# Kernel optimization log

Hardware: AMD Instinct MI355X
Metric: run time of the kernel (lower is better)

Reference implementation:

```python
"""Hybrid bidirectional encoder layer applied to two request groups with shared weights.
Per layer: RMSNorm -> one combined input projection whose columns are split between two parallel
head groups (A: chunked spatial-gating MLP, B: mixture of dilated sliding-window attentions with ALiBi,
combined by softmax denominators) -> per-group RMSNorm -> concat -> one output projection -> residual;
RMSNorm -> 4-head cross-attention into 256 memory tokens -> residual;
RMSNorm -> gated MLP with centred depthwise conv (width 3) -> residual. Final RMSNorm.
Inputs: x_prompt (BATCH,SEQ,D_MODEL), x_sample (DEC_BATCH,DEC_SEQ,D_MODEL),
mem_prompt (BATCH,N_MEM,D_MODEL), mem_sample (DEC_BATCH,N_MEM,D_MODEL), per-layer weights stacked on a leading DEPTH axis.
Outputs: (y_prompt (BATCH,SEQ,D_MODEL), y_sample (DEC_BATCH,DEC_SEQ,D_MODEL)).
"""
import jax, jax.numpy as jnp
from jax import lax


D_MODEL = 4096
BATCH = 1
SEQ = 16384
DEPTH = 1
DEC_BATCH = 8
DEC_SEQ = 2048

HEAD_DIM = 128
A_HEADS = 16
A_WIDTH = A_HEADS * HEAD_DIM
CHUNK = 128
B_HEADS = 16
B_WIDTH = B_HEADS * HEAD_DIM
DILATION_PATTERNS = ((128, 1), (512, 4), (2048, 16))
MIX_WIDTH = A_WIDTH + B_WIDTH
IN_WIDTH = 2 * A_WIDTH + 3 * B_WIDTH
N_MEM = 256
X_HEADS = 4
X_WIDTH = X_HEADS * HEAD_DIM
D_FF = 11008
CONV_WIDTH = 3
EPS = 1e-6
NEG = -1e30


def rmsnorm(x, g):
    xf = x.astype(jnp.float32)
    y = xf * lax.rsqrt(jnp.mean(xf * xf, axis=-1, keepdims=True) + EPS)
    return (y * g.astype(jnp.float32)).astype(x.dtype)


def layernorm(x, g, b):
    xf = x.astype(jnp.float32)
    mu = jnp.mean(xf, axis=-1, keepdims=True)
    var = jnp.mean(jnp.square(xf - mu), axis=-1, keepdims=True)
    y = (xf - mu) * lax.rsqrt(var + EPS)
    return (y * g.astype(jnp.float32) + b.astype(jnp.float32)).astype(x.dtype)


def alibi_slopes(n_heads):
    return jnp.exp2(-8.0 * jnp.arange(1, n_heads + 1, dtype=jnp.float32) / n_heads)


def spatial_gating(z, ln_g, ln_b, w_s, b_s):
    u, v = jnp.split(z, 2, axis=-1)
    v = layernorm(v, ln_g, ln_b)
    B, S, _ = v.shape
    v = v.reshape(B, S // CHUNK, CHUNK, A_HEADS, HEAD_DIM)
    mixed = jnp.einsum('gts,bcsge->bctge', w_s, v) + b_s.T[None, None, :, :, None]
    return u * mixed.reshape(B, S, A_WIDTH)


def dilated_window_attention(q, k, v, slopes, window, dilation):
    B, S, H, E = q.shape
    half = (window // 2) // dilation
    blk = half
    unit = dilation * blk
    Sp = -(-S // unit) * unit
    nb = Sp // unit
    pad = ((0, 0), (0, Sp - S), (0, 0), (0, 0))

    def to_blocks(a):
        return jnp.pad(a, pad).reshape(B, nb, blk, dilation, H, E)

    def with_neighbours(a):
        ap = jnp.pad(a, ((0, 0), (1, 1)) + ((0, 0),) * (a.ndim - 2))
        return jnp.concatenate([ap[:, :-2], ap[:, 1:-1], ap[:, 2:]], axis=2)

    qb = to_blocks(q).astype(jnp.float32)
    kb = with_neighbours(to_blocks(k)).astype(jnp.float32)
    vb = with_neighbours(to_blocks(v)).astype(jnp.float32)
    valid = (jnp.arange(Sp) < S).reshape(1, nb, blk, dilation)
    kvalid = with_neighbours(valid)

    s = jnp.einsum('bnirhe,bnjrhe->bnrhij', qb, kb) * (HEAD_DIM ** -0.5)
    dist = jnp.abs(jnp.arange(3 * blk)[None, :] - blk - jnp.arange(blk)[:, None])
    bias = -slopes[:, None, None] * (dist * dilation).astype(jnp.float32)
    mask = (dist <= half)[None, None, None, None] & kvalid.transpose(0, 1, 3, 2)[:, :, :, None, None, :]
    s = jnp.where(mask, s + bias, NEG)
    m = jnp.max(s, axis=-1, keepdims=True)
    p = jnp.exp(s - m)
    den = jnp.sum(p, axis=-1, keepdims=True)
    o = jnp.einsum('bnrhij,bnjrhe->bnirhe', p / den, vb)
    lse = (m + jnp.log(den))[..., 0]
    o = o.reshape(B, Sp, H, E)[:, :S]
    lse = lse.transpose(0, 1, 4, 2, 3).reshape(B, Sp, H)[:, :S]
    return o, lse


def dilated_attention_mixture(q, k, v):
    slopes = alibi_slopes(B_HEADS)
    outs, lses = [], []
    for window, dilation in DILATION_PATTERNS:
        o, lse = dilated_window_attention(q, k, v, slopes, window, dilation)
        outs.append(o)
        lses.append(lse)
    w = jax.nn.softmax(jnp.stack(lses, axis=0), axis=0)
    o = jnp.einsum('pbsh,pbshe->bshe', w, jnp.stack(outs, axis=0))
    return o.astype(q.dtype)


def memory_cross_attention(h, mem, mem_g, w_xq, w_xkv, w_xo):
    B, S, _ = h.shape
    q = (h @ w_xq).reshape(B, S, X_HEADS, HEAD_DIM)
    kv = (rmsnorm(mem, mem_g) @ w_xkv).reshape(B, mem.shape[1], 2, X_HEADS, HEAD_DIM)
    k, v = kv[:, :, 0], kv[:, :, 1]
    s = jnp.einsum('bshe,bnhe->bhsn', q.astype(jnp.float32), k.astype(jnp.float32)) * (HEAD_DIM ** -0.5)
    p = jax.nn.softmax(s, axis=-1)
    o = jnp.einsum('bhsn,bnhe->bshe', p, v.astype(jnp.float32)).astype(h.dtype)
    return o.reshape(B, S, X_WIDTH) @ w_xo


def conv_gated_ffn(h, w_up, conv_w, conv_b, w_down):
    S = h.shape[1]
    z = h @ w_up
    r = CONV_WIDTH // 2
    zp = jnp.pad(z, ((0, 0), (r, r), (0, 0)))
    z = sum(zp[:, i:i + S] * conv_w[i] for i in range(CONV_WIDTH)) + conv_b
    gate, val = jnp.split(z, 2, axis=-1)
    return (jax.nn.silu(gate) * val) @ w_down


def encoder_layer(x, mem, norm_mix_g, w_in, sg_ln_g, sg_ln_b, sg_w, sg_b, grp_a_g, grp_b_g, w_out,
                  norm_x_g, mem_norm_g, w_xq, w_xkv, w_xo, norm_ffn_g, w_up, conv_w, conv_b, w_down):
    B, S, _ = x.shape
    h = rmsnorm(x, norm_mix_g)
    proj = h @ w_in
    za = proj[..., :2 * A_WIDTH]
    qkv = proj[..., 2 * A_WIDTH:].reshape(B, S, 3, B_HEADS, HEAD_DIM)
    a_out = spatial_gating(jax.nn.gelu(za), sg_ln_g, sg_ln_b, sg_w, sg_b)
    b_out = dilated_attention_mixture(qkv[:, :, 0], qkv[:, :, 1], qkv[:, :, 2]).reshape(B, S, B_WIDTH)
    mixed = jnp.concatenate([rmsnorm(a_out, grp_a_g), rmsnorm(b_out, grp_b_g)], axis=-1)
    x = x + mixed @ w_out
    x = x + memory_cross_attention(rmsnorm(x, norm_x_g), mem, mem_norm_g, w_xq, w_xkv, w_xo)
    x = x + conv_gated_ffn(rmsnorm(x, norm_ffn_g), w_up, conv_w, conv_b, w_down)
    return x


def setup_inputs(seed: int = 0) -> dict:
    key = jax.random.key(seed)
    ks = jax.random.split(key, 24)
    f32 = jnp.float32

    def nrm(k, shape, scale):
        return jax.random.normal(k, shape, f32) * scale

    def gain(k, shape):
        return 1.0 + 0.01 * jax.random.normal(k, shape, f32)

    L = DEPTH
    return {
        'x_prompt': nrm(ks[0], (BATCH, SEQ, D_MODEL), 1.0),
        'x_sample': nrm(ks[1], (DEC_BATCH, DEC_SEQ, D_MODEL), 1.0),
        'mem_prompt': nrm(ks[2], (BATCH, N_MEM, D_MODEL), 1.0),
        'mem_sample': nrm(ks[3], (DEC_BATCH, N_MEM, D_MODEL), 1.0),
        'norm_mix_g': gain(ks[4], (L, D_MODEL)),
        'w_in': nrm(ks[5], (L, D_MODEL, IN_WIDTH), D_MODEL ** -0.5),
        'sg_ln_g': gain(ks[6], (L, A_WIDTH)),
        'sg_ln_b': nrm(ks[7], (L, A_WIDTH), 0.01),
        'sg_w': nrm(ks[8], (L, A_HEADS, CHUNK, CHUNK), CHUNK ** -0.5),
        'sg_b': gain(ks[9], (L, A_HEADS, CHUNK)),
        'grp_a_g': gain(ks[10], (L, A_WIDTH)),
        'grp_b_g': gain(ks[11], (L, B_WIDTH)),
        'w_out': nrm(ks[12], (L, MIX_WIDTH, D_MODEL), MIX_WIDTH ** -0.5),
        'norm_x_g': gain(ks[13], (L, D_MODEL)),
        'mem_norm_g': gain(ks[14], (L, D_MODEL)),
        'w_xq': nrm(ks[15], (L, D_MODEL, X_WIDTH), D_MODEL ** -0.5),
        'w_xkv': nrm(ks[16], (L, D_MODEL, 2 * X_WIDTH), D_MODEL ** -0.5),
        'w_xo': nrm(ks[17], (L, X_WIDTH, D_MODEL), X_WIDTH ** -0.5),
        'norm_ffn_g': gain(ks[18], (L, D_MODEL)),
        'w_up': nrm(ks[19], (L, D_MODEL, 2 * D_FF), D_MODEL ** -0.5),
        'conv_w': nrm(ks[20], (L, CONV_WIDTH, 2 * D_FF), CONV_WIDTH ** -0.5),
        'conv_b': nrm(ks[21], (L, 2 * D_FF), 0.01),
        'w_down': nrm(ks[22], (L, D_FF, D_MODEL), D_FF ** -0.5),
        'final_g': gain(ks[23], (D_MODEL,)),
    }


def reference(x_prompt, x_sample, mem_prompt, mem_sample, norm_mix_g, w_in, sg_ln_g, sg_ln_b, sg_w, sg_b,
              grp_a_g, grp_b_g, w_out, norm_x_g, mem_norm_g, w_xq, w_xkv, w_xo, norm_ffn_g, w_up,
              conv_w, conv_b, w_down, final_g):
    layer_params = (norm_mix_g, w_in, sg_ln_g, sg_ln_b, sg_w, sg_b, grp_a_g, grp_b_g, w_out,
                    norm_x_g, mem_norm_g, w_xq, w_xkv, w_xo, norm_ffn_g, w_up, conv_w, conv_b, w_down)

    def run(x, mem):
        for l in range(DEPTH):
            x = encoder_layer(x, mem, *[p[l] for p in layer_params])
        return rmsnorm(x, final_g)

    y_prompt = run(x_prompt, mem_prompt)
    y_sample = run(x_sample, mem_sample)
    return (y_prompt, y_sample)
```

## Files before the change

### kernel.hip

```cpp
#include <hip/hip_runtime.h>
#include <cstdio>
#include <cstdint>
namespace pg8 {
#define PG8_LAS __attribute__((address_space(3)))
typedef unsigned short bf16_t;
typedef short bf16x8 __attribute__((ext_vector_type(8)));
typedef float f32x4 __attribute__((ext_vector_type(4)));
typedef unsigned u32x4 __attribute__((ext_vector_type(4)));
constexpr int BM = 256, BK = 64, HALF = 128, HTB = HALF * BK * 2  , STAGE_BYTES = 8 * HTB, NXCD = 8, WGM = 8;

__host__ __device__ __forceinline__ int lds_byte(int r, int c) { const int st = (r >> 4) * 2 + (c >> 5), rr = r & 15, cc = c & 31, ob = rr * 64 + cc * 2; return st * 1024 + (ob ^ (((ob >> 9) & 1) << 5)); }
__host__ __device__ __forceinline__ void stage_rc(int b, int& R, int& C) { const int st = b / 1024, sb = b % 1024, swz = sb ^ (((sb >> 9) & 1) << 5); R = (st >> 1) * 16 + swz / 64; C = (st & 1) * 32 + (swz % 64) / 2; }
__host__ __device__ __forceinline__ int perm32(int rho) { const int n = rho >> 4, i = rho & 15; return 8 * (i >> 2) + 4 * n + (i & 3); }

struct Unit { int pm, pn; };
struct Gemm { const bf16_t* A; const bf16_t* Bt; int M, N, K; };

struct StaticOrder {
    int nM, nN, nwg, G, c;
    __host__ __device__ void init(int M, int N, int G_, int c_) { nM = M / BM; nN = N / BM; nwg = nM * nN; G = G_; c = c_; }
    __host__ __device__ bool next(int i, Unit& u) const {
        const long L = (long)i * G + c; if (L >= nwg) return false;
        int wgid = (int)L; { const int q = nwg / NXCD, r = nwg % NXCD, xcd = wgid % NXCD, off = wgid / NXCD; wgid = (xcd < r ? xcd * (q + 1) : r * (q + 1) + (xcd - r) * q) + off; }
        const int nig = WGM * nN, gid = wgid / nig, fm = gid * WGM, gsz = (nM - fm) < WGM ? (nM - fm) : WGM;
// ... 72 lines not shown
        const int rowl = wr * 64 + fr, col0 = u.pn * BM + wc * 32 + 8 * fq;
        const float* bp = (u.pm < split_pm) ? base0 + (size_t)u.pm * BM * ldc : base1 + (size_t)(u.pm - split_pm) * BM * ldc;
        float* op = out + (size_t)u.pm * BM * ldc;
        f32x4 gv[2][2];
#pragma unroll
        for (int bj = 0; bj < 2; ++bj)
#pragma unroll
            for (int n = 0; n < 2; ++n) gv[bj][n] = hn ? *(const f32x4*)(g + col0 + bj * HALF + 4 * n) : (f32x4){0.f, 0.f, 0.f, 0.f};
#pragma unroll
        for (int ai = 0; ai < 2; ++ai)
#pragma unroll
            for (int m = 0; m < 4; ++m) { const int r = rowl + ai * HALF + m * 16; const size_t off = (size_t)r * ldc + col0; float sq = 0.f;
#pragma unroll
                for (int bj = 0; bj < 2; ++bj) {
                    const f32x4 x0 = *(const f32x4*)(bp + off + bj * HALF) + acc[ai][bj][m][0], x1 = *(const f32x4*)(bp + off + bj * HALF + 4) + acc[ai][bj][m][1];
                    *(f32x4*)(op + off + bj * HALF) = x0; *(f32x4*)(op + off + bj * HALF + 4) = x1;
                    sq += (x0[0] * x0[0] + x0[1] * x0[1]) + (x0[2] * x0[2] + x0[3] * x0[3]) + (x1[0] * x1[0] + x1[1] * x1[1]) + (x1[2] * x1[2] + x1[3] * x1[3]);
                    if (hn) { const f32x4 h0 = x0 * gv[bj][0], h1 = x1 * gv[bj][1];
                        u32x4 w; w.x = cvt_pk_bf16(h0[0], h0[1]); w.y = cvt_pk_bf16(h0[2], h0[3]); w.z = cvt_pk_bf16(h1[0], h1[1]); w.w = cvt_pk_bf16(h1[2], h1[3]);
                        *(u32x4*)(hn + (size_t)u.pm * BM * ldc + off + bj * HALF) = w; } }
                sq += __shfl_xor(sq, 16); sq += __shfl_xor(sq, 32);
                if (fq == 0) __hip_atomic_fetch_add(ssq + (size_t)u.pm * BM + r, sq, __ATOMIC_RELAXED, __HIP_MEMORY_SCOPE_AGENT);
                asm volatile("" ::: "memory"); }
    }
};

template <class Epi, class Sched, bool ALIGN_EPI = false, bool SP2 = false>
__device__ __forceinline__ void gemm_phase(PG8_LAS unsigned char* lds, const Gemm g, const Sched& S, const Epi& E) {
    int tid_ = threadIdx.x; asm volatile("" : "+v"(tid_));
    const int tid = tid_, wid = __builtin_amdgcn_readfirstlane(tid >> 6), lane = tid & 63, wr = wid >> 2, wc = wid & 3, fr = lane & 15, fq = lane >> 4;
    const int K = g.K, nt = K / BK;
    unsigned voffA[2], voffB[2];
#pragma unroll
    for (int i = 0; i < 2; ++i) { int R, C; stage_rc(tid * 16 + i * 8192, R, C); const int Rb = Epi::PERM ? ((R & ~31) + perm32(R & 31)) : R;
        voffA[i] = (unsigned)(R * K + C) * 2u; voffB[i] = (unsigned)(Rb * K + C) * 2u; }
    const size_t kstep = (size_t)(BK * 2);
    const size_t hstep = (size_t)HALF * K * 2;
    const size_t tstep = 2 * hstep;
    const unsigned ldsw = (unsigned)wid * 1024u;
    const int aoff = lds_byte(wr * 64 + fr, fq * 8), boff = lds_byte(wc * 32 + fr, fq * 8);
#define PG8_SA(b, h) (((b) * 2 + (h)) * HTB)
#define PG8_SB(b, h) ((4 + (b) * 2 + (h)) * HTB)
#define PG8_STAGE(bufoff, gbase, voff) do { _Pragma("unroll") for (int _i = 0; _i < 2; ++_i) \
        __builtin_amdgcn_global_load_lds((const unsigned*)((const char*)(gbase) + (voff)[_i]), (PG8_LAS unsigned*)(lds + (bufoff) + ldsw + _i * 8192), 16, 0, 0); } while (0)
#define PG8_LDA(dst, b, h) do { _Pragma("unroll") for (int m = 0; m < 4; ++m) _Pragma("unroll") for (int k = 0; k < 2; ++k) dst[m][k] = *(const PG8_LAS bf16x8*)(lds + PG8_SA(b, h) + aoff + m * 2048 + k * 1024); } while (0)
#define PG8_LDB(dst, b, h) do { _Pragma("unroll") for (int n = 0; n < 2; ++n) _Pragma("unroll") for (int k = 0; k < 2; ++k) dst[n][k] = *(const PG8_LAS bf16x8*)(lds + PG8_SB(b, h) + boff + n * 2048 + k * 1024); } while (0)
// ... 94 lines not shown
#undef PG8_WAIT_V
#undef PG8_WAIT_L
#undef PG8_BAR
#undef PG8_SCHED
}
}

constexpr int NWAVES = 8;
constexpr int DM = 4096, MTOK = 32768, MPROMPT = 16384, SEQ_S = 2048;
constexpr int HD = 128, NHEAD = 16, AWID = 2048, BWID = 2048, INW = 10240, NMEMROWS = 2304, XW = 512, XHEADS = 4, DFF = 11008;
constexpr int QOFF = 4096, KOFF = 6144, VOFF = 8192;
constexpr float EPS = 1e-6f;
constexpr float LOG2E = 1.4426950408889634f;
constexpr float QSCALE = 0.08838834764831845f * LOG2E;

constexpr size_t MiB = 1u << 20;
constexpr size_t WS_CTL = 0, CTL_ZERO_BYTES = 1 * MiB;
constexpr size_t WS_SGW = 1 * MiB;
constexpr size_t WS_WIN = 2 * MiB, WS_WOUT = 82 * MiB, WS_WXQ = 114 * MiB, WS_WXKV = 118 * MiB, WS_WXO = 126 * MiB, WS_WUP = 130 * MiB, WS_WDN = 302 * MiB;
constexpr size_t WS_HN = 388 * MiB;
constexpr size_t WS_PROJ = 644 * MiB;
constexpr size_t WS_MEMN = 1284 * MiB;
constexpr size_t WS_KVX = 1302 * MiB;
constexpr size_t WS_END = 1307 * MiB;
constexpr size_t PJ_QX = 0, PJ_OX = 32 * MiB, PJ_H2 = 64 * MiB;
constexpr size_t PJ_Z = 0, PJ_G = 368 * MiB;
constexpr size_t OUT_OP = 0, OP_STRIDE = 128 * MiB, OUT_LSE = 384 * MiB;
constexpr int CW_BAR = 4096;
constexpr int CW_SSQ1 = 16384, CW_SSQ2 = CW_SSQ1 + MTOK, CW_SSQ3 = CW_SSQ2 + MTOK;
static_assert((CW_SSQ3 + MTOK) * 4 <= (int)CTL_ZERO_BYTES, "CTL words inside the memset region");

constexpr int RING_OFF = 0, RING_BYTES = 131072;
constexpr int LDSCTL_OFF = RING_BYTES, MISC_OFF = LDSCTL_OFF + 320;
constexpr int LDS_BYTES = 147456;
constexpr int IMG_PITCH = 320;

#define GAS __attribute__((address_space(1)))
#define LAS __attribute__((address_space(3)))
typedef unsigned short bf16;
typedef unsigned v4u __attribute__((ext_vector_type(4)));
typedef unsigned v2u __attribute__((ext_vector_type(2)));
typedef float f32x4 __attribute__((ext_vector_type(4)));
typedef float f32x16 __attribute__((ext_vector_type(16)));
typedef short bf16x8 __attribute__((ext_vector_type(8)));
typedef short s16x4 __attribute__((ext_vector_type(4)));
typedef GAS unsigned gu32;
#define RLX_AGENT __ATOMIC_RELAXED, __HIP_MEMORY_SCOPE_AGENT
#define LDS_WAIT() asm volatile("s_waitcnt lgkmcnt(0)" ::: "memory")
#define VM_WAIT() asm volatile("s_waitcnt vmcnt(0)" ::: "memory")
#define SBAR() __builtin_amdgcn_sched_barrier(0)
__device__ __forceinline__ unsigned pk2(float lo, float hi) { return pg8::cvt_pk_bf16(lo, hi); }
__device__ __forceinline__ float bflo(unsigned w) { return __uint_as_float(w << 16); }
__device__ __forceinline__ float bfhi(unsigned w) { return __uint_as_float(w & 0xffff0000u); }

#define XB_TMO      128
#define XB_XCNT(j)  (256  + 64 * (j))
#define XB_XSUB(j)  (1280 + 64 * (j))
// ... 49 lines not shown
            __builtin_amdgcn_fence(__ATOMIC_ACQUIRE, "agent");
            xb_add(&bar[XB_XGEN(b.x)], 1u);
            asm volatile("s_waitcnt vmcnt(0)" ::: "memory");
        } else {
            XB_SPIN(xb_ld(&bar[XB_XGEN(b.x)]) == gen, bar);
            __builtin_amdgcn_fence(__ATOMIC_ACQUIRE, "agent");
            asm volatile("s_waitcnt vmcnt(0)" ::: "memory");
        }
    }
    __syncthreads();
}

__device__ __forceinline__ float wave_sum(float v) {
#pragma unroll
    for (int o = 1; o < 64; o <<= 1) v += __shfl_xor(v, o);
    return v;
}
__device__ __forceinline__ float half_swap_sum(float v) { const auto rr = __builtin_amdgcn_permlane32_swap(__float_as_uint(v), __float_as_uint(v), false, false); return __uint_as_float(rr[0]) + __uint_as_float(rr[1]); }
__device__ __forceinline__ float half_swap_max(float v) { const auto rr = __builtin_amdgcn_permlane32_swap(__float_as_uint(v), __float_as_uint(v), false, false); return fmaxf(__uint_as_float(rr[0]), __uint_as_float(rr[1])); }
__device__ __forceinline__ int crow(int r, int hi) { return (r & 3) + 8 * (r >> 2) + 4 * hi; }
__device__ __forceinline__ s16x4 tr_read(unsigned addr) { s16x4 r; asm volatile("ds_read_b64_tr_b16 %0, %1" : "=&v"(r) : "v"(addr) : "memory"); return r; }
#define PK8(L, H) (bf16x8){L[0], L[1], L[2], L[3], H[0], H[1], H[2], H[3]}

__device__ __forceinline__ void p0_transpose_item(const float* W, int K, int N, bf16* WT, LAS float* scr, int item, int lane) {
    const int nblk = N / 32, kb = item / nblk, nb = item % nblk, k0 = 64 * kb, n0 = 32 * nb;
#pragma unroll 8
    for (int i = 0; i < 32; ++i) { const int kk = 2 * i + (lane >> 5); scr[kk * 33 + (lane & 31)] = W[(size_t)(k0 + kk) * N + n0 + (lane & 31)]; }
    LDS_WAIT(); asm volatile("" ::: "memory");
    const int c = lane & 7;
#pragma unroll
    for (int j = 0; j < 4; ++j) { const int n = (lane >> 3) + 8 * j; const LAS float* s = scr + (8 * c) * 33 + n;
        v4u o; o.x = pk2(s[0 * 33], s[1 * 33]); o.y = pk2(s[2 * 33], s[3 * 33]); o.z = pk2(s[4 * 33], s[5 * 33]); o.w = pk2(s[6 * 33], s[7 * 33]);
        *(GAS v4u*)(WT + (size_t)(n0 + n) * K + k0 + 8 * c) = o; }
    LDS_WAIT(); asm volatile("" ::: "memory");
}
__device__ __forceinline__ void rms_row_to_bf16(const float* xrow, const float* g, bf16* orow, int lane) {
    const GAS f32x4* xr = (const GAS f32x4*)xrow + lane; const GAS f32x4* gr = (const GAS f32x4*)g + lane;
    f32x4 v[16]; float s = 0.f;
#pragma unroll
    for (int j = 0; j < 16; ++j) { v[j] = xr[64 * j]; s += (v[j].x * v[j].x + v[j].y * v[j].y) + (v[j].z * v[j].z + v[j].w * v[j].w); }
    const float rstd = 1.0f / sqrtf(wave_sum(s) * (1.f / DM) + EPS);
    GAS v2u* o8 = (GAS v2u*)orow + lane;
#pragma unroll
    for (int j = 0; j < 16; ++j) { const f32x4 gg = gr[64 * j]; v2u w; w.x = pk2(v[j].x * rstd * gg.x, v[j].y * rstd * gg.y); w.y = pk2(v[j].z * rstd * gg.z, v[j].w * rstd * gg.w); o8[64 * j] = w; }
}
__device__ __forceinline__ void rms_row_inplace(float* xrow, const float* g, int lane) {
    GAS f32x4* xr = (GAS f32x4*)xrow + lane; const GAS f32x4* gr = (const GAS f32x4*)g + lane;
    f32x4 v[16]; float s = 0.f;
#pragma unroll
    for (int j = 0; j < 16; ++j) { v[j] = xr[64 * j]; s += (v[j].x * v[j].x + v[j].y * v[j].y) + (v[j].z * v[j].z + v[j].w * v[j].w); }
    const float rstd = 1.0f / sqrtf(wave_sum(s) * (1.f / DM) + EPS);
#pragma unroll
    for (int j = 0; j < 16; ++j) { const f32x4 gg = gr[64 * j]; xr[64 * j] = v[j] * rstd * gg; }
}

template <bool DIL>
// ... 56 lines not shown
    const float inv = 1.0f / l;
#pragma unroll
    for (int d = 0; d < 4; ++d)
#pragma unroll
        for (int g4 = 0; g4 < 4; ++g4) { v2u w; w.x = pk2(o[d][4 * g4] * inv, o[d][4 * g4 + 1] * inv); w.y = pk2(o[d][4 * g4 + 2] * inv, o[d][4 * g4 + 3] * inv);
            *(GAS v2u*)(orow + 32 * d + 8 * g4 + 4 * hi) = w; }
}

struct Args { const float* in[24]; float* out; unsigned char* ws; int ph_lo, ph_hi; };
enum { I_XP = 0, I_XS, I_MEMP, I_MEMS, I_NMIXG, I_WIN, I_SGLNG, I_SGLNB, I_SGW, I_SGB, I_GAG, I_GBG, I_WOUT, I_NXG, I_MEMG, I_WXQ, I_WXKV, I_WXO, I_NFFNG, I_WUP, I_CONVW, I_CONVB, I_WDN, I_FING };

__global__ void __launch_bounds__(NWAVES * 64, 2) fwd_kernel(Args args) {
    extern __shared__ __attribute__((aligned(16))) unsigned char lds_raw[];
    LAS unsigned char* lds = (LAS unsigned char*)lds_raw;
    volatile LAS unsigned* MISC = (volatile LAS unsigned*)(lds + MISC_OFF);
    const int tid = threadIdx.x, lane = tid & 63, wave = __builtin_amdgcn_readfirstlane(tid >> 6);
    const int G = gridDim.x, gw = blockIdx.x * NWAVES + wave, NGW = G * NWAVES;
    unsigned char* ws = args.ws;
    gu32* ctl = (gu32*)(ws + WS_CTL);
    bf16* SGWB = (bf16*)(ws + WS_SGW);
    bf16* Win_t = (bf16*)(ws + WS_WIN); bf16* Wout_t = (bf16*)(ws + WS_WOUT); bf16* Wxq_t = (bf16*)(ws + WS_WXQ); bf16* Wxkv_t = (bf16*)(ws + WS_WXKV);
    bf16* Wxo_t = (bf16*)(ws + WS_WXO); bf16* Wup_t = (bf16*)(ws + WS_WUP); bf16* Wdn_t = (bf16*)(ws + WS_WDN);
    bf16* HN = (bf16*)(ws + WS_HN); bf16* PROJ = (bf16*)(ws + WS_PROJ); bf16* MEMN = (bf16*)(ws + WS_MEMN); bf16* KVX = (bf16*)(ws + WS_KVX);
    bf16* QX = (bf16*)(ws + WS_PROJ + PJ_QX); bf16* OX = (bf16*)(ws + WS_PROJ + PJ_OX); bf16* ZB = (bf16*)(ws + WS_PROJ + PJ_Z); bf16* GB = (bf16*)(ws + WS_PROJ + PJ_G);
    float* OUT = args.out;
    unsigned char* outb = (unsigned char*)args.out;
    float* LSE = (float*)(outb + OUT_LSE);
    bf16* H2 = (bf16*)(ws + WS_PROJ + PJ_H2);
    float* SSQ1 = (float*)(ws + WS_CTL) + CW_SSQ1; float* SSQ2 = (float*)(ws + WS_CTL) + CW_SSQ2; float* SSQ3 = (float*)(ws + WS_CTL) + CW_SSQ3;

    for (int u = tid; u < (LDS_BYTES - LDSCTL_OFF) / 4; u += NWAVES * 64) ((LAS unsigned*)(lds + LDSCTL_OFF))[u] = 0u;
    __syncthreads();
    XcdBarrier bar = xcd_barrier_post((unsigned*)(ctl + CW_BAR), MISC + 8);
#define GRID_BAR() xcd_barrier(bar)
    const int lo = args.ph_lo, hi_ph = args.ph_hi;
#ifdef PHMASK
#define IN(k) ((PHMASK >> (k)) & 1)
#else
#define IN(k) (lo <= (k) && (k) < hi_ph)
#endif

    if (IN(0)) {
        LAS float* scr = (LAS float*)(lds + RING_OFF + wave * 16384);
        constexpr int I_1 = (DM / 64) * (INW / 32), I_2 = (DM / 64) * (DM / 32), I_3 = (DM / 64) * (XW / 32), I_4 = (DM / 64) * (2 * XW / 32), I_5 = (XW / 64) * (DM / 32),
                      I_6 = (DM / 64) * (2 * DFF / 32), I_7 = (DFF / 64) * (DM / 32);
        constexpr int NITEMS = I_1 + I_2 + I_3 + I_4 + I_5 + I_6 + I_7;
        for (int it = gw; it < NITEMS; it += NGW) {
            int r = it;
            if (r < I_1) { p0_transpose_item(args.in[I_WIN], DM, INW, Win_t, scr, r, lane); continue; } r -= I_1;
            if (r < I_2) { p0_transpose_item(args.in[I_WOUT], DM, DM, Wout_t, scr, r, lane); continue; } r -= I_2;
            if (r < I_3) { p0_transpose_item(args.in[I_WXQ], DM, XW, Wxq_t, scr, r, lane); continue; } r -= I_3;
            if (r < I_4) { p0_transpose_item(args.in[I_WXKV], DM, 2 * XW, Wxkv_t, scr, r, lane); continue; } r -= I_4;
            if (r < I_5) { p0_transpose_item(args.in[I_WXO], XW, DM, Wxo_t, scr, r, lane); continue; } r -= I_5;
            if (r < I_6) { p0_transpose_item(args.in[I_WUP], DM, 2 * DFF, Wup_t, scr, r, lane); continue; } r -= I_6;
            p0_transpose_item(args.in[I_WDN], DFF, DM, Wdn_t, scr, r, lane);
        }
        for (int i = blockIdx.x * 512 + tid; i < NHEAD * 128 * 128 / 2; i += G * 512) { const float2 v = ((const float2*)args.in[I_SGW])[i]; ((unsigned*)SGWB)[i] = pk2(v.x, v.y); }
        for (int mrow = gw; mrow < MTOK; mrow += NGW) {
            const float* xr = mrow < MPROMPT ? args.in[I_XP] + (size_t)mrow * DM : args.in[I_XS] + (size_t)(mrow - MPROMPT) * DM;
            rms_row_to_bf16(xr, args.in[I_NMIXG], HN + (size_t)mrow * DM, lane); }
        for (int mrow = gw; mrow < NMEMROWS; mrow += NGW) {
            const float* xr = mrow < 256 ? args.in[I_MEMP] + (size_t)mrow * DM : args.in[I_MEMS] + (size_t)(mrow - 256) * DM;
            rms_row_to_bf16(xr, args.in[I_MEMG], MEMN + (size_t)mrow * DM, lane); }
        GRID_BAR();
    }

    if (IN(1)) {
        { pg8::Gemm g{HN, Win_t, MTOK, INW, DM}; pg8::StaticOrder S; S.init(MTOK, INW, G, (int)blockIdx.x);
          pg8::EpiInProj E{PROJ, INW, QSCALE};
          pg8::gemm_phase<pg8::EpiInProj, pg8::StaticOrder, true, true>(lds + RING_OFF, g, S, E); }
        { pg8::Gemm g{MEMN, Wxkv_t, NMEMROWS, 2 * XW, DM}; pg8::StaticOrder S; S.init(NMEMROWS, 2 * XW, G, (int)blockIdx.x);
          pg8::EpiBf16S E{KVX, 2 * XW, 1.0f, nullptr};
          pg8::gemm_phase<pg8::EpiBf16S, pg8::StaticOrder, true, true>(lds + RING_OFF, g, S, E); }
        GRID_BAR();
    }

    if (IN(2)) {
// ... 183 lines not shown
            f32x16 o[4];
#pragma unroll
            for (int dd = 0; dd < 4; ++dd)
#pragma unroll
                for (int i = 0; i < 16; ++i) o[dd][i] = 0.f;
            float m = -1e30f, l = 0.f;
            for (int kt = 0; kt < 8; ++kt) {
                const bf16* kp = KVX + (size_t)(mrow0 + 32 * kt + c) * (2 * XW) + xh * HD + 8 * hi;
                const bf16* vp = KVX + (size_t)(mrow0 + 32 * kt + (lane >> 4)) * (2 * XW) + XW + xh * HD + 8 * (lane & 15);
                attn_tile<false>(o, m, l, qf, kp, vp, (size_t)4 * 2 * XW, img, 0.f, lane, 0);
            }
            attn_store(o, l, OX + (size_t)(R + c) * XW + xh * HD, hi);
        }
        GRID_BAR();
    }
    if (IN(8)) {
        pg8::Gemm g{OX, Wxo_t, MTOK, DM, XW}; pg8::StaticOrder S; S.init(MTOK, DM, G, (int)blockIdx.x);
        pg8::EpiResNorm E{OUT, OUT, 1 << 30, OUT, DM, HN, args.in[I_NFFNG], SSQ2};
        pg8::gemm_phase<pg8::EpiResNorm, pg8::StaticOrder, true, true>(lds + RING_OFF, g, S, E);
        GRID_BAR();
    }
    if (IN(10)) {
        const float* cw = args.in[I_CONVW]; const float* cb = args.in[I_CONVB];
#pragma unroll
        for (int ch = 0; ch < 4; ++ch) {
            const int p_lo = 32 * ch - (ch == 1 ? 1 : 0), np = 32 + (ch < 2 ? 1 : 0), zrow0 = p_lo * 256, r0 = 8192 * ch;
            { pg8::Gemm g{HN + (size_t)zrow0 * DM, Wup_t, np * 256, 2 * DFF, DM}; pg8::StaticOrder S; S.init(np * 256, 2 * DFF, G, (int)blockIdx.x);
              pg8::EpiBf16S E{ZB, 2 * DFF, 1.0f, SSQ2 + zrow0};
              pg8::gemm_phase<pg8::EpiBf16S, pg8::StaticOrder, true, true>(lds + RING_OFF, g, S, E); }
            GRID_BAR();
            { constexpr int NCC = DFF / 8, NRB = 8192 / 16;
              for (int item = blockIdx.x * 512 + tid; item < NCC * NRB; item += G * 512) {
                  const int cc = item % NCC, rb = item / NCC, col = 8 * cc, t0 = r0 + 16 * rb;
                  float wg[3][8], wv[3][8], bg[8], bvv[8];
#pragma unroll
                  for (int k = 0; k < 3; ++k)
#pragma unroll
                      for (int j = 0; j < 8; ++j) { wg[k][j] = cw[k * (2 * DFF) + col + j]; wv[k][j] = cw[k * (2 * DFF) + DFF + col + j]; }
#pragma unroll
                  for (int j = 0; j < 8; ++j) { bg[j] = cb[col + j]; bvv[j] = cb[DFF + col + j]; }
                  const bf16* zbase = ZB + (size_t)(t0 - zrow0) * (2 * DFF) + col;
                  v4u gp, gc, gn, vp, vc, vn;
                  const bool first_has_prev = (t0 < MPROMPT) ? (t0 != 0) : ((t0 & (SEQ_S - 1)) != 0);
                  if (first_has_prev) { gp = *(const GAS v4u*)(zbase - (size_t)(2 * DFF)); vp = *(const GAS v4u*)(zbase - (size_t)(2 * DFF) + DFF); } else { gp = (v4u){0u, 0u, 0u, 0u}; vp = gp; }
                  gc = *(const GAS v4u*)(zbase); vc = *(const GAS v4u*)(zbase + DFF);
                  for (int rr = 0; rr < 16; ++rr) { const int t = t0 + rr;
                      const bool has_next = (t < MPROMPT) ? (t != MPROMPT - 1) : ((t & (SEQ_S - 1)) != SEQ_S - 1);
                      if (has_next) { gn = *(const GAS v4u*)(zbase + (size_t)(rr + 1) * (2 * DFF)); vn = *(const GAS v4u*)(zbase + (size_t)(rr + 1) * (2 * DFF) + DFF); } else { gn = (v4u){0u, 0u, 0u, 0u}; vn = gn; }
                      float og[8];
#define CG(j, P, C, N, VP, VC, VN, SEL) { const float zg = SEL(P) * wg[0][j] + SEL(C) * wg[1][j] + SEL(N) * wg[2][j] + bg[j]; const float zv = SEL(VP) * wv[0][j] + SEL(VC) * wv[1][j] + SEL(VN) * wv[2][j] + bvv[j]; \
                          og[j] = zg * __builtin_amdgcn_rcpf(1.0f + __builtin_amdgcn_exp2f(-LOG2E * zg)) * zv; }
                      CG(0, gp.x, gc.x, gn.x, vp.x, vc.x, vn.x, bflo) CG(1, gp.x, gc.x, gn.x, vp.x, vc.x, vn.x, bfhi)
                      CG(2, gp.y, gc.y, gn.y, vp.y, vc.y, vn.y, bflo) CG(3, gp.y, gc.y, gn.y, vp.y, vc.y, vn.y, bfhi)
                      CG(4, gp.z, gc.z, gn.z, vp.z, vc.z, vn.z, bflo) CG(5, gp.z, gc.z, gn.z, vp.z, vc.z, vn.z, bfhi)
                      CG(6, gp.w, gc.w, gn.w, vp.w, vc.w, vn.w, bflo) CG(7, gp.w, gc.w, gn.w, vp.w, vc.w, vn.w, bfhi)
#undef CG
                      v4u o; o.x = pk2(og[0], og[1]); o.y = pk2(og[2], og[3]); o.z = pk2(og[4], og[5]); o.w = pk2(og[6], og[7]);
                      *(GAS v4u*)(GB + (size_t)(t - r0) * DFF + col) = o;
                      gp = gc; gc = gn; vp = vc; vc = vn; }
              } }
            GRID_BAR();
            { pg8::Gemm g{GB, Wdn_t, 8192, DM, DFF}; pg8::StaticOrder S; S.init(8192, DM, G, (int)blockIdx.x);
              float* ob = OUT + (size_t)r0 * DM;
              pg8::EpiResNorm E{ob, ob, 1 << 30, ob, DM, nullptr, nullptr, SSQ3 + r0};
              pg8::gemm_phase<pg8::EpiResNorm, pg8::StaticOrder, true, true>(lds + RING_OFF, g, S, E); }
            GRID_BAR();
        }
    }
    if (IN(11)) {
        const GAS f32x4* gp = (const GAS f32x4*)args.in[I_FING]; GAS f32x4* op = (GAS f32x4*)OUT;
        const int nth = G * 512;
        for (int i0 = blockIdx.x * 512 + tid; i0 < MTOK * (DM / 4); i0 += 4 * nth) {
            f32x4 v[4];
#pragma unroll
            for (int k = 0; k < 4; ++k) v[k] = op[i0 + k * nth];
#pragma unroll
            for (int k = 0; k < 4; ++k) { const int i = i0 + k * nth; const float rs = __builtin_amdgcn_rsqf(SSQ3[i >> 10] * (1.0f / DM) + EPS); op[i] = v[k] * rs * gp[i & 1023]; }
        }
    }
#undef IN
#undef GRID_BAR
}

extern "C" void kernel_launch(void* const* d_in, const int* in_sizes, int n_in, void* d_out, int out_size, void* d_ws, size_t ws_size, hipStream_t stream) {
    static int grid = 0;
    if (grid == 0) {
        if (n_in != 24 || out_size != MTOK * DM || ws_size < WS_END) { fprintf(stderr, "kernel_launch: unexpected shapes (n_in %d, out %d, ws %zu)\n", n_in, out_size, ws_size); grid = -1; return; }
        int dev = 0, cus = 0, per_cu = 0;
        if (hipGetDevice(&dev) != hipSuccess || hipDeviceGetAttribute(&cus, hipDeviceAttributeMultiprocessorCount, dev) != hipSuccess) { grid = -1; return; }
        if (hipFuncSetAttribute((const void*)fwd_kernel, hipFuncAttributeMaxDynamicSharedMemorySize, LDS_BYTES) != hipSuccess) { fprintf(stderr, "kernel_launch: hipFuncSetAttribute failed\n"); grid = -1; return; }
// ... 14 lines not shown
```

Before: 13.24 ms.

## Fuse depthwise conv and SiLU gating into up-projection GEMM epilogue

The FFN up-projection GEMM now applies the RMS scale, the width-3 depthwise conv and the SiLU gate directly in its epilogue. It uses DPP lane rotations and an LDS exchange for neighbouring rows, and interleaves the W_up columns so each tile holds matching gate and value columns. Tile-boundary rows are written to a small fp32 edge buffer and fixed up in a separate pass. This removes the bf16 Z intermediate round trip and the four-chunk loop with its extra grid barriers, in exchange for a heavier epilogue and reuse of the W_in workspace region for edges.

```diff
diff --git a/kernel.hip b/kernel.hip
--- a/kernel.hip
+++ b/kernel.hip
@@ -118,6 +118,102 @@
                 sq += __shfl_xor(sq, 16); sq += __shfl_xor(sq, 32);
                 if (fq == 0) __hip_atomic_fetch_add(ssq + (size_t)u.pm * BM + r, sq, __ATOMIC_RELAXED, __HIP_MEMORY_SCOPE_AGENT);
                 asm volatile("" ::: "memory"); }
+    }
+};
+
+__device__ __forceinline__ float dpp_ror1(float x) { return __builtin_bit_cast(float, __builtin_amdgcn_update_dpp(0, __builtin_bit_cast(int, x), 0x121, 0xf, 0xf, false)); }
+__device__ __forceinline__ float dpp_rol1(float x) { return __builtin_bit_cast(float, __builtin_amdgcn_update_dpp(0, __builtin_bit_cast(int, x), 0x12f, 0xf, 0xf, false)); }
+__device__ __forceinline__ unsigned dpp_ror1u(unsigned x) { return (unsigned)__builtin_amdgcn_update_dpp(0, (int)x, 0x121, 0xf, 0xf, false); }
+__device__ __forceinline__ unsigned dpp_rol1u(unsigned x) { return (unsigned)__builtin_amdgcn_update_dpp(0, (int)x, 0x12f, 0xf, 0xf, false); }
+__device__ __forceinline__ float bfsel(unsigned w, int h) { return __uint_as_float(h ? (w & 0xffff0000u) : (w << 16)); }
+struct EpiConvGate {
+    static constexpr bool PERM = true, AFTER_DRAIN = false;
+    bf16_t* Gout; const float* ssq; const float* cw; const float* cb; float* edge; PG8_LAS float* xch; int dff;
+    __device__ __forceinline__ void operator()(const f32x4 (&acc_)[2][2][4][2], const Unit& u, int wr, int wc, int fr_, int fq_) const {
+        const f32x4 (&acc)[2][2][4][2] = acc_;
+        int fr = fr_, fq = fq_; asm volatile("" : "+v"(fr), "+v"(fq));
+        const int wave = wr * 4 + wc, lc = 32 * wc + 8 * fq, cg = u.pn * HALF + lc, cv = dff + cg;
+        const int ldw = 2 * dff;
+        const bool f0 = (fr == 0), f15 = (fr == 15);
+        PG8_LAS float* my = xch + wave * 256 + fq * 16;
+        const unsigned rowb = (unsigned)(u.pm * BM + wr * 64 + fr);
+        unsigned zp[2][2][4][2][2];
+#pragma unroll
+        for (int ai = 0; ai < 2; ++ai)
+#pragma unroll
+            for (int m = 0; m < 4; ++m) {
+                const float rs = __builtin_amdgcn_rsqf(ssq[rowb + (unsigned)(ai * HALF + m * 16)] * (1.0f / 4096.0f) + 1e-6f);
+                f32x4 z[2][2];
+#pragma unroll
+                for (int bj = 0; bj < 2; ++bj)
+#pragma unroll
+                    for (int n = 0; n < 2; ++n) z[bj][n] = acc[ai][bj][m][n] * rs;
+                if (m == 0 && f0) {
+#pragma unroll
+                    for (int bj = 0; bj < 2; ++bj)
+#pragma unroll
+                        for (int n = 0; n < 2; ++n) *(PG8_LAS f32x4*)(my + (ai * 2 + 0) * 64 + (bj * 2 + n) * 4) = z[bj][n]; }
+                if (m == 3 && f15) {
+#pragma unroll
+                    for (int bj = 0; bj < 2; ++bj)
+#pragma unroll
+                        for (int n = 0; n < 2; ++n) *(PG8_LAS f32x4*)(my + (ai * 2 + 1) * 64 + (bj * 2 + n) * 4) = z[bj][n]; }
+                if (ai == 0 && m == 0 && wr == 0 && fr < 2) { float* ep = edge + ((size_t)u.pm * 4 + fr) * ldw;
+#pragma unroll
+                    for (int n = 0; n < 2; ++n) { *(f32x4*)(ep + cg + 4 * n) = z[0][n]; *(f32x4*)(ep + cv + 4 * n) = z[1][n]; } }
+                if (ai == 1 && m == 3 && wr == 1 && fr >= 14) { float* ep = edge + ((size_t)u.pm * 4 + (fr - 12)) * ldw;
+#pragma unroll
+                    for (int n = 0; n < 2; ++n) { *(f32x4*)(ep + cg + 4 * n) = z[0][n]; *(f32x4*)(ep + cv + 4 * n) = z[1][n]; } }
+#pragma unroll
+                for (int bj = 0; bj < 2; ++bj)
+#pragma unroll
+                    for (int n = 0; n < 2; ++n) { zp[ai][bj][m][n][0] = cvt_pk_bf16(z[bj][n][0], z[bj][n][1]); zp[ai][bj][m][n][1] = cvt_pk_bf16(z[bj][n][2], z[bj][n][3]); }
+                asm volatile("" : "+v"(zp[ai][0][m][0][0]), "+v"(zp[ai][0][m][0][1]), "+v"(zp[ai][0][m][1][0]), "+v"(zp[ai][0][m][1][1]), "+v"(zp[ai][1][m][0][0]), "+v"(zp[ai][1][m][0][1]), "+v"(zp[ai][1][m][1][0]), "+v"(zp[ai][1][m][1][1]));
+            }
+        asm volatile("s_waitcnt lgkmcnt(0)" ::: "memory"); __builtin_amdgcn_s_barrier(); asm volatile("" ::: "memory");
+#pragma unroll
+        for (int n = 0; n < 2; ++n) {
+#pragma unroll
+            for (int ai = 0; ai < 2; ++ai) {
+                asm volatile("" ::: "memory");
+                f32x4 w0[2], w1[2], w2[2], bb[2], T[2], B[2];
+                int tw = -1, tai = 0, bw = -1, bai = 0;
+                if (wr == 1) { tw = wc; tai = ai; } else if (ai == 1) { tw = 4 + wc; tai = 0; }
+                if (wr == 0) { bw = 4 + wc; bai = ai; } else if (ai == 0) { bw = wc; bai = 1; }
+#pragma unroll
+                for (int bj = 0; bj < 2; ++bj) { const int c = (bj ? cv : cg) + 4 * n;
+                    w0[bj] = *(const f32x4*)(cw + c); w1[bj] = *(const f32x4*)(cw + ldw + c); w2[bj] = *(const f32x4*)(cw + 2 * ldw + c); bb[bj] = *(const f32x4*)(cb + c);
+                    T[bj] = (tw >= 0) ? *(const PG8_LAS f32x4*)(xch + tw * 256 + fq * 16 + (tai * 2 + 1) * 64 + (bj * 2 + n) * 4) : (f32x4){0.f, 0.f, 0.f, 0.f};
+                    B[bj] = (bw >= 0) ? *(const PG8_LAS f32x4*)(xch + bw * 256 + fq * 16 + (bai * 2 + 0) * 64 + (bj * 2 + n) * 4) : (f32x4){0.f, 0.f, 0.f, 0.f}; }
+                unsigned gpk[4][2];
+#pragma unroll
+                for (int jp = 0; jp < 2; ++jp) {
+                    float zc[2][2][4];
+#pragma unroll
+                    for (int bj = 0; bj < 2; ++bj) {
+                        unsigned rw[4], lw[4];
+#pragma unroll
+                        for (int m = 0; m < 4; ++m) { rw[m] = dpp_ror1u(zp[ai][bj][m][n][jp]); lw[m] = dpp_rol1u(zp[ai][bj][m][n][jp]); }
+#pragma unroll
+                        for (int h = 0; h < 2; ++h) { const int j = 2 * jp + h;
+                            const float w0a = f0 ? 0.f : w0[bj][j], w0b = f0 ? w0[bj][j] : 0.f, w2a = f15 ? 0.f : w2[bj][j], w2b = f15 ? w2[bj][j] : 0.f;
+#pragma unroll
+                            for (int m = 0; m < 4; ++m) { const float v = bfsel(zp[ai][bj][m][n][jp], h), r = bfsel(rw[m], h), l = bfsel(lw[m], h);
+                                const float P = (m == 0) ? T[bj][j] : bfsel(rw[m - 1], h), N = (m == 3) ? B[bj][j] : bfsel(lw[m + 1], h);
+                                zc[bj][h][m] = bb[bj][j] + w1[bj][j] * v + w0a * r + w0b * P + w2a * l + w2b * N; } }
+                    }
+#pragma unroll
+                    for (int m = 0; m < 4; ++m) { float gv[2];
+#pragma unroll
+                        for (int h = 0; h < 2; ++h) { const float zg = zc[0][h][m]; gv[h] = zg * __builtin_amdgcn_rcpf(1.0f + __builtin_amdgcn_exp2f(-1.4426950408889634f * zg)) * zc[1][h][m]; }
+                        gpk[m][jp] = cvt_pk_bf16(gv[0], gv[1]); }
+                }
+#pragma unroll
+                for (int m = 0; m < 4; ++m) { const int R = ai * HALF + wr * 64 + m * 16 + fr;
+                    if (R != 0 && R != BM - 1) { typedef unsigned u32x2v __attribute__((ext_vector_type(2))); u32x2v w; w.x = gpk[m][0]; w.y = gpk[m][1];
+                        *(u32x2v*)(Gout + (size_t)(u.pm * BM + R) * dff + cg + 4 * n) = w; } }
+            }
+        }
     }
 };
 
@@ -258,9 +354,9 @@
 constexpr size_t WS_PROJ = 644 * MiB;
 constexpr size_t WS_MEMN = 1284 * MiB;
 constexpr size_t WS_KVX = 1302 * MiB;
-constexpr size_t WS_END = 1307 * MiB;
+constexpr size_t WS_END = 1332 * MiB;
 constexpr size_t PJ_QX = 0, PJ_OX = 32 * MiB, PJ_H2 = 64 * MiB;
-constexpr size_t PJ_Z = 0, PJ_G = 368 * MiB;
+constexpr size_t WS_EDGE = WS_WIN;
 constexpr size_t OUT_OP = 0, OP_STRIDE = 128 * MiB, OUT_LSE = 384 * MiB;
 constexpr int CW_BAR = 4096;
 constexpr int CW_SSQ1 = 16384, CW_SSQ2 = CW_SSQ1 + MTOK, CW_SSQ3 = CW_SSQ2 + MTOK;
@@ -269,6 +365,7 @@
 constexpr int RING_OFF = 0, RING_BYTES = 131072;
 constexpr int LDSCTL_OFF = RING_BYTES, MISC_OFF = LDSCTL_OFF + 320;
 constexpr int LDS_BYTES = 147456;
+constexpr int XCH_OFF = 133120;
 constexpr int IMG_PITCH = 320;
 
 #define GAS __attribute__((address_space(1)))
@@ -364,8 +461,10 @@
 __device__ __forceinline__ s16x4 tr_read(unsigned addr) { s16x4 r; asm volatile("ds_read_b64_tr_b16 %0, %1" : "=&v"(r) : "v"(addr) : "memory"); return r; }
 #define PK8(L, H) (bf16x8){L[0], L[1], L[2], L[3], H[0], H[1], H[2], H[3]}
 
+template <bool GATEMAP = false>
 __device__ __forceinline__ void p0_transpose_item(const float* W, int K, int N, bf16* WT, LAS float* scr, int item, int lane) {
     const int nblk = N / 32, kb = item / nblk, nb = item % nblk, k0 = 64 * kb, n0 = 32 * nb;
+    const int r0 = GATEMAP ? ((n0 < N / 2) ? 256 * (n0 / 128) + (n0 % 128) : 256 * ((n0 - N / 2) / 128) + 128 + ((n0 - N / 2) % 128)) : n0;
 #pragma unroll 8
     for (int i = 0; i < 32; ++i) { const int kk = 2 * i + (lane >> 5); scr[kk * 33 + (lane & 31)] = W[(size_t)(k0 + kk) * N + n0 + (lane & 31)]; }
     LDS_WAIT(); asm volatile("" ::: "memory");
@@ -373,7 +472,7 @@
 #pragma unroll
     for (int j = 0; j < 4; ++j) { const int n = (lane >> 3) + 8 * j; const LAS float* s = scr + (8 * c) * 33 + n;
         v4u o; o.x = pk2(s[0 * 33], s[1 * 33]); o.y = pk2(s[2 * 33], s[3 * 33]); o.z = pk2(s[4 * 33], s[5 * 33]); o.w = pk2(s[6 * 33], s[7 * 33]);
-        *(GAS v4u*)(WT + (size_t)(n0 + n) * K + k0 + 8 * c) = o; }
+        *(GAS v4u*)(WT + (size_t)(r0 + n) * K + k0 + 8 * c) = o; }
     LDS_WAIT(); asm volatile("" ::: "memory");
 }
 __device__ __forceinline__ void rms_row_to_bf16(const float* xrow, const float* g, bf16* orow, int lane) {
@@ -476,7 +575,7 @@
     bf16* Win_t = (bf16*)(ws + WS_WIN); bf16* Wout_t = (bf16*)(ws + WS_WOUT); bf16* Wxq_t = (bf16*)(ws + WS_WXQ); bf16* Wxkv_t = (bf16*)(ws + WS_WXKV);
     bf16* Wxo_t = (bf16*)(ws + WS_WXO); bf16* Wup_t = (bf16*)(ws + WS_WUP); bf16* Wdn_t = (bf16*)(ws + WS_WDN);
     bf16* HN = (bf16*)(ws + WS_HN); bf16* PROJ = (bf16*)(ws + WS_PROJ); bf16* MEMN = (bf16*)(ws + WS_MEMN); bf16* KVX = (bf16*)(ws + WS_KVX);
-    bf16* QX = (bf16*)(ws + WS_PROJ + PJ_QX); bf16* OX = (bf16*)(ws + WS_PROJ + PJ_OX); bf16* ZB = (bf16*)(ws + WS_PROJ + PJ_Z); bf16* GB = (bf16*)(ws + WS_PROJ + PJ_G);
+    bf16* QX = (bf16*)(ws + WS_PROJ + PJ_QX); bf16* OX = (bf16*)(ws + WS_PROJ + PJ_OX); bf16* GB = (bf16*)(ws + WS_PROJ); float* EDGE = (float*)(ws + WS_EDGE);
     float* OUT = args.out;
     unsigned char* outb = (unsigned char*)args.out;
     float* LSE = (float*)(outb + OUT_LSE);
@@ -506,7 +605,7 @@
             if (r < I_3) { p0_transpose_item(args.in[I_WXQ], DM, XW, Wxq_t, scr, r, lane); continue; } r -= I_3;
             if (r < I_4) { p0_transpose_item(args.in[I_WXKV], DM, 2 * XW, Wxkv_t, scr, r, lane); continue; } r -= I_4;
             if (r < I_5) { p0_transpose_item(args.in[I_WXO], XW, DM, Wxo_t, scr, r, lane); continue; } r -= I_5;
-            if (r < I_6) { p0_transpose_item(args.in[I_WUP], DM, 2 * DFF, Wup_t, scr, r, lane); continue; } r -= I_6;
+            if (r < I_6) { p0_transpose_item<true>(args.in[I_WUP], DM, 2 * DFF, Wup_t, scr, r, lane); continue; } r -= I_6;
             p0_transpose_item(args.in[I_WDN], DFF, DM, Wdn_t, scr, r, lane);
         }
         for (int i = blockIdx.x * 512 + tid; i < NHEAD * 128 * 128 / 2; i += G * 512) { const float2 v = ((const float2*)args.in[I_SGW])[i]; ((unsigned*)SGWB)[i] = pk2(v.x, v.y); }
@@ -736,50 +835,36 @@
     }
     if (IN(10)) {
         const float* cw = args.in[I_CONVW]; const float* cb = args.in[I_CONVB];
-#pragma unroll
-        for (int ch = 0; ch < 4; ++ch) {
-            const int p_lo = 32 * ch - (ch == 1 ? 1 : 0), np = 32 + (ch < 2 ? 1 : 0), zrow0 = p_lo * 256, r0 = 8192 * ch;
-            { pg8::Gemm g{HN + (size_t)zrow0 * DM, Wup_t, np * 256, 2 * DFF, DM}; pg8::StaticOrder S; S.init(np * 256, 2 * DFF, G, (int)blockIdx.x);
-              pg8::EpiBf16S E{ZB, 2 * DFF, 1.0f, SSQ2 + zrow0};
-              pg8::gemm_phase<pg8::EpiBf16S, pg8::StaticOrder, true, true>(lds + RING_OFF, g, S, E); }
-            GRID_BAR();
-            { constexpr int NCC = DFF / 8, NRB = 8192 / 16;
-              for (int item = blockIdx.x * 512 + tid; item < NCC * NRB; item += G * 512) {
-                  const int cc = item % NCC, rb = item / NCC, col = 8 * cc, t0 = r0 + 16 * rb;
-                  float wg[3][8], wv[3][8], bg[8], bvv[8];
-#pragma unroll
-                  for (int k = 0; k < 3; ++k)
-#pragma unroll
-                      for (int j = 0; j < 8; ++j) { wg[k][j] = cw[k * (2 * DFF) + col + j]; wv[k][j] = cw[k * (2 * DFF) + DFF + col + j]; }
-#pragma unroll
-                  for (int j = 0; j < 8; ++j) { bg[j] = cb[col + j]; bvv[j] = cb[DFF + col + j]; }
-                  const bf16* zbase = ZB + (size_t)(t0 - zrow0) * (2 * DFF) + col;
-                  v4u gp, gc, gn, vp, vc, vn;
-                  const bool first_has_prev = (t0 < MPROMPT) ? (t0 != 0) : ((t0 & (SEQ_S - 1)) != 0);
-                  if (first_has_prev) { gp = *(const GAS v4u*)(zbase - (size_t)(2 * DFF)); vp = *(const GAS v4u*)(zbase - (size_t)(2 * DFF) + DFF); } else { gp = (v4u){0u, 0u, 0u, 0u}; vp = gp; }
-                  gc = *(const GAS v4u*)(zbase); vc = *(const GAS v4u*)(zbase + DFF);
-                  for (int rr = 0; rr < 16; ++rr) { const int t = t0 + rr;
-                      const bool has_next = (t < MPROMPT) ? (t != MPROMPT - 1) : ((t & (SEQ_S - 1)) != SEQ_S - 1);
-                      if (has_next) { gn = *(const GAS v4u*)(zbase + (size_t)(rr + 1) * (2 * DFF)); vn = *(const GAS v4u*)(zbase + (size_t)(rr + 1) * (2 * DFF) + DFF); } else { gn = (v4u){0u, 0u, 0u, 0u}; vn = gn; }
-                      float og[8];
-#define CG(j, P, C, N, VP, VC, VN, SEL) { const float zg = SEL(P) * wg[0][j] + SEL(C) * wg[1][j] + SEL(N) * wg[2][j] + bg[j]; const float zv = SEL(VP) * wv[0][j] + SEL(VC) * wv[1][j] + SEL(VN) * wv[2][j] + bvv[j]; \
-                          og[j] = zg * __builtin_amdgcn_rcpf(1.0f + __builtin_amdgcn_exp2f(-LOG2E * zg)) * zv; }
-                      CG(0, gp.x, gc.x, gn.x, vp.x, vc.x, vn.x, bflo) CG(1, gp.x, gc.x, gn.x, vp.x, vc.x, vn.x, bfhi)
-                      CG(2, gp.y, gc.y, gn.y, vp.y, vc.y, vn.y, bflo) CG(3, gp.y, gc.y, gn.y, vp.y, vc.y, vn.y, bfhi)
-                      CG(4, gp.z, gc.z, gn.z, vp.z, vc.z, vn.z, bflo) CG(5, gp.z, gc.z, gn.z, vp.z, vc.z, vn.z, bfhi)
-                      CG(6, gp.w, gc.w, gn.w, vp.w, vc.w, vn.w, bflo) CG(7, gp.w, gc.w, gn.w, vp.w, vc.w, vn.w, bfhi)
-#undef CG
-                      v4u o; o.x = pk2(og[0], og[1]); o.y = pk2(og[2], og[3]); o.z = pk2(og[4], og[5]); o.w = pk2(og[6], og[7]);
-                      *(GAS v4u*)(GB + (size_t)(t - r0) * DFF + col) = o;
-                      gp = gc; gc = gn; vp = vc; vc = vn; }
-              } }
-            GRID_BAR();
-            { pg8::Gemm g{GB, Wdn_t, 8192, DM, DFF}; pg8::StaticOrder S; S.init(8192, DM, G, (int)blockIdx.x);
-              float* ob = OUT + (size_t)r0 * DM;
-              pg8::EpiResNorm E{ob, ob, 1 << 30, ob, DM, nullptr, nullptr, SSQ3 + r0};
-              pg8::gemm_phase<pg8::EpiResNorm, pg8::StaticOrder, true, true>(lds + RING_OFF, g, S, E); }
-            GRID_BAR();
-        }
+        { pg8::Gemm g{HN, Wup_t, MTOK, 2 * DFF, DM}; pg8::StaticOrder S; S.init(MTOK, 2 * DFF, G, (int)blockIdx.x);
+          pg8::EpiConvGate E{GB, SSQ2, cw, cb, EDGE, (LAS float*)(lds + XCH_OFF), DFF};
+          pg8::gemm_phase<pg8::EpiConvGate, pg8::StaticOrder, true, true>(lds + RING_OFF, g, S, E); }
+        GRID_BAR();
+        { constexpr int NC4 = DFF / 4, LDW = 2 * DFF;
+          for (int item = blockIdx.x * 512 + tid; item < (MTOK / 256) * 2 * NC4; item += G * 512) {
+              const int c4 = item % NC4, pe = item / NC4, pm = pe >> 1, bot = pe & 1, col = 4 * c4, t = 256 * pm + (bot ? 255 : 0);
+              const bool has_prev = (t < MPROMPT) ? (t != 0) : ((t & (SEQ_S - 1)) != 0), has_next = (t < MPROMPT) ? (t != MPROMPT - 1) : ((t & (SEQ_S - 1)) != SEQ_S - 1);
+              const float* ep = EDGE + (size_t)pm * 4 * LDW;
+              const f32x4 z4 = {0.f, 0.f, 0.f, 0.f};
+              f32x4 pg, pv, cg4, cv4, ng, nv;
+              if (!bot) { const float* pp = ep - LDW;
+                  pg = has_prev ? *(const GAS f32x4*)(pp + col) : z4; pv = has_prev ? *(const GAS f32x4*)(pp + DFF + col) : z4;
+                  cg4 = *(const GAS f32x4*)(ep + col); cv4 = *(const GAS f32x4*)(ep + DFF + col); ng = *(const GAS f32x4*)(ep + LDW + col); nv = *(const GAS f32x4*)(ep + LDW + DFF + col); }
+              else { const float* np_ = ep + 4 * LDW;
+                  pg = *(const GAS f32x4*)(ep + 2 * LDW + col); pv = *(const GAS f32x4*)(ep + 2 * LDW + DFF + col); cg4 = *(const GAS f32x4*)(ep + 3 * LDW + col); cv4 = *(const GAS f32x4*)(ep + 3 * LDW + DFF + col);
+                  ng = has_next ? *(const GAS f32x4*)(np_ + col) : z4; nv = has_next ? *(const GAS f32x4*)(np_ + DFF + col) : z4; }
+              const f32x4 zg = pg * *(const GAS f32x4*)(cw + col) + cg4 * *(const GAS f32x4*)(cw + LDW + col) + ng * *(const GAS f32x4*)(cw + 2 * LDW + col) + *(const GAS f32x4*)(cb + col);
+              const f32x4 zv = pv * *(const GAS f32x4*)(cw + DFF + col) + cv4 * *(const GAS f32x4*)(cw + LDW + DFF + col) + nv * *(const GAS f32x4*)(cw + 2 * LDW + DFF + col) + *(const GAS f32x4*)(cb + DFF + col);
+              float gg[4];
+#pragma unroll
+              for (int j = 0; j < 4; ++j) gg[j] = zg[j] * __builtin_amdgcn_rcpf(1.0f + __builtin_amdgcn_exp2f(-LOG2E * zg[j])) * zv[j];
+              v2u o; o.x = pk2(gg[0], gg[1]); o.y = pk2(gg[2], gg[3]);
+              *(GAS v2u*)(GB + (size_t)t * DFF + col) = o;
+          } }
+        GRID_BAR();
+        { pg8::Gemm g{GB, Wdn_t, MTOK, DM, DFF}; pg8::StaticOrder S; S.init(MTOK, DM, G, (int)blockIdx.x);
+          pg8::EpiResNorm E{OUT, OUT, 1 << 30, OUT, DM, nullptr, nullptr, SSQ3};
+          pg8::gemm_phase<pg8::EpiResNorm, pg8::StaticOrder, true, true>(lds + RING_OFF, g, S, E); }
+        GRID_BAR();
     }
     if (IN(11)) {
         const GAS f32x4* gp = (const GAS f32x4*)args.in[I_FING]; GAS f32x4* op = (GAS f32x4*)OUT;
```

Result: faster. 12.69 ms (-4.2%).
